# Performance work log

Hardware: AMD Instinct MI355X
Metric: run time of the kernel (lower is better)

Reference implementation:

```python
"""Two-layer hybrid decoder trunk with parallel head groups (Hymba-style).

Each layer: x <- x + W_out[ concat( gMLP-chunk-group(h), HGRN2-group(h) ) ],  h = RMSNorm(x)
            x <- x + squared-ReLU MLP(RMSNorm(x))
followed by one final RMSNorm.

Inputs : x (BATCH, SEQ, D_MODEL) float32 plus per-layer parameters stacked on a leading DEPTH axis.
Output : (BATCH, SEQ, D_MODEL).
"""
import jax, jax.numpy as jnp
from jax import lax

D_MODEL = 1024
BATCH = 4
SEQ = 4096
DEPTH = 2

D_MIX = D_MODEL
D_A = D_MIX // 2
D_B = D_MIX - D_A
A_GROUPS = 4
A_GROUP_DIM = D_A // A_GROUPS
A_CHUNK = 128
B_HEADS = 4
B_HEAD_DIM = D_B // B_HEADS
B_CHUNK = 64
D_IN = 2 * D_A + 4 * D_B
D_FF = 4 * D_MODEL
EPS = 1e-6


def rms_norm(x, w):
    x32 = x.astype(jnp.float32)
    y = x32 * lax.rsqrt(jnp.mean(jnp.square(x32), axis=-1, keepdims=True) + EPS)
    return (y * w.astype(jnp.float32)).astype(x.dtype)


def group_rms_norm(x, w, groups):
    lead = x.shape[:-1]
    x32 = x.astype(jnp.float32).reshape(*lead, groups, -1)
    y = x32 * lax.rsqrt(jnp.mean(jnp.square(x32), axis=-1, keepdims=True) + EPS)
    y = y.reshape(*lead, -1) * w.astype(jnp.float32)
    return y.astype(x.dtype)


def gmlp_chunk_mixer(u, v, w_s, b_s, g_v, g_out):
    """Causal chunked spatial gating: y = u * (tril(W_s) v + b) within 128-position chunks.
    u, v: (B, S, D_A); w_s: (A_GROUPS, A_CHUNK, A_CHUNK); b_s: (A_GROUPS, A_CHUNK)."""
    bsz, seq, _ = u.shape
    n_chunks = seq // A_CHUNK
    v = group_rms_norm(v, g_v, A_GROUPS)
    v = v.reshape(bsz, n_chunks, A_CHUNK, A_GROUPS, A_GROUP_DIM)
    w_causal = w_s * jnp.tril(jnp.ones((A_CHUNK, A_CHUNK), w_s.dtype))
    mixed = jnp.einsum('gts,bnsgc->bntgc', w_causal, v) + b_s.T[:, :, None]
    y = u * mixed.reshape(bsz, seq, D_A)
    return group_rms_norm(y, g_out, A_GROUPS)


def hgrn2_chunkwise(q, k, v, log_f):
    """S_t = diag(f_t) S_{t-1} + k_t v_t^T,  o_t = S_t^T q_t, with k_t = 1 - f_t.
    q, k, log_f: (B, S, H, DK); v: (B, S, H, DV). Returns (B, S, H*DV) in float32."""
    bsz, seq, heads, dk = q.shape
    dv = v.shape[-1]
    n_chunks = seq // B_CHUNK

    def to_chunks(t):
        return t.reshape(bsz, n_chunks, B_CHUNK, heads, t.shape[-1]).transpose(1, 0, 3, 2, 4)

    qc, kc, vc, gc = (to_chunks(t) for t in (q, k, v, log_f))
    bc = jnp.cumsum(gc, axis=-2)
    causal = jnp.tril(jnp.ones((B_CHUNK, B_CHUNK), bool))[:, :, None]

    def step(state, inp):
        qb, kb, vb, bb = inp
        diff = bb[:, :, :, None, :] - bb[:, :, None, :, :]
        decay = jnp.exp(jnp.where(causal, diff, -jnp.inf))
        scores = jnp.einsum('bhtk,bhsk,bhtsk->bhts', qb, kb, decay)
        o_intra = jnp.einsum('bhts,bhsv->bhtv', scores, vb)
        o_inter = jnp.einsum('bhtk,bhkv->bhtv', qb * jnp.exp(bb), state)
        b_last = bb[:, :, -1, :]
        new_state = state * jnp.exp(b_last)[..., None] + jnp.einsum(
            'bhsk,bhsv->bhkv', kb * jnp.exp(b_last[:, :, None, :] - bb), vb)
        return new_state, o_intra + o_inter

    state0 = jnp.zeros((bsz, heads, dk, dv), jnp.float32)
    _, out = lax.scan(step, state0, (qc, kc, vc, bc))
    return out.transpose(1, 0, 3, 2, 4).reshape(bsz, seq, heads * dv)


def hybrid_mixer(h, w_in, w_s, b_s, g_v, g_a_out, lb, g_b_out, w_out):
    bsz, seq, _ = h.shape
    z = h @ w_in
    za_u, za_v, zq, zf, zi, zg = jnp.split(
        z, [D_A, 2 * D_A, 2 * D_A + D_B, 2 * D_A + 2 * D_B, 2 * D_A + 3 * D_B], axis=-1)

    y_a = gmlp_chunk_mixer(jax.nn.gelu(za_u), jax.nn.gelu(za_v), w_s, b_s, g_v, g_a_out)

    z32 = zf.astype(jnp.float32)
    lb32 = lb.astype(jnp.float32)
    log_f = jnp.logaddexp(jnp.log(lb32), jnp.log1p(-lb32) + jax.nn.log_sigmoid(z32))
    k = (1.0 - lb32) * jax.nn.sigmoid(-z32)
    shp = (bsz, seq, B_HEADS, B_HEAD_DIM)
    o_b = hgrn2_chunkwise(zq.astype(jnp.float32).reshape(shp), k.reshape(shp),
                          zi.astype(jnp.float32).reshape(shp), log_f.reshape(shp))
    y_b = group_rms_norm(o_b.astype(h.dtype), g_b_out, B_HEADS) * jax.nn.silu(zg)

    return jnp.concatenate([y_a, y_b], axis=-1) @ w_out


def sqrelu_mlp(h, w_up, w_down):
    return jnp.square(jax.nn.relu(h @ w_up)) @ w_down


def setup_inputs(seed: int = 0) -> dict:
    key = jax.random.key(seed)
    ks = jax.random.split(key, 16)
    nrm = jax.random.normal
    f32 = jnp.float32
    return {
        "x": nrm(ks[0], (BATCH, SEQ, D_MODEL), f32),
        "norm_mix": 1.0 + 0.02 * nrm(ks[1], (DEPTH, D_MODEL), f32),
        "w_in": nrm(ks[2], (DEPTH, D_MODEL, D_IN), f32) * D_MODEL ** -0.5,
        "spatial_w": nrm(ks[3], (DEPTH, A_GROUPS, A_CHUNK, A_CHUNK), f32) * A_CHUNK ** -0.5,
        "spatial_b": 1.0 + 0.1 * nrm(ks[4], (DEPTH, A_GROUPS, A_CHUNK), f32),
        "norm_v": 1.0 + 0.02 * nrm(ks[5], (DEPTH, D_A), f32),
        "norm_a_out": 1.0 + 0.02 * nrm(ks[6], (DEPTH, D_A), f32),
        "lower_bounds": 0.5 * nrm(ks[7], (DEPTH, D_B), f32),
        "norm_b_out": 1.0 + 0.02 * nrm(ks[8], (DEPTH, D_B), f32),
        "w_out": nrm(ks[9], (DEPTH, D_MIX, D_MODEL), f32) * D_MIX ** -0.5,
        "norm_mlp": 1.0 + 0.02 * nrm(ks[10], (DEPTH, D_MODEL), f32),
        "w_up": nrm(ks[11], (DEPTH, D_MODEL, D_FF), f32) * D_MODEL ** -0.5,
        "w_down": nrm(ks[12], (DEPTH, D_FF, D_MODEL), f32) * D_FF ** -0.5,
        "norm_final": 1.0 + 0.02 * nrm(ks[13], (D_MODEL,), f32),
    }


def reference(x, norm_mix, w_in, spatial_w, spatial_b, norm_v, norm_a_out, lower_bounds,
              norm_b_out, w_out, norm_mlp, w_up, w_down, norm_final):
    lb_all = jnp.cumsum(jax.nn.softmax(lower_bounds.astype(jnp.float32), axis=0), axis=0)
    lb_all = lb_all - lb_all[0:1]
    for l in range(DEPTH):
        h = rms_norm(x, norm_mix[l])
        x = x + hybrid_mixer(h, w_in[l], spatial_w[l], spatial_b[l], norm_v[l], norm_a_out[l],
                             lb_all[l], norm_b_out[l], w_out[l])
        h = rms_norm(x, norm_mlp[l])
        x = x + sqrelu_mlp(h, w_up[l], w_down[l])
    return rms_norm(x, norm_final)
```

## Files before the change

### kernel.hip

```cpp
#include <hip/hip_runtime.h>
#include <hip/hip_cooperative_groups.h>
#include <cstdio>
#include <cstdint>
namespace cg = cooperative_groups;
namespace pg8 {
#define PG8_LAS __attribute__((address_space(3)))
typedef unsigned short bf16_t;
typedef short bf16x8 __attribute__((ext_vector_type(8)));
typedef float f32x4 __attribute__((ext_vector_type(4)));
typedef unsigned u32x4 __attribute__((ext_vector_type(4)));
constexpr int BM = 256, BK = 64, HALF = 128, HTB = HALF * BK * 2  , STAGE_BYTES = 8 * HTB, NXCD = 8, WGM = 8;

__host__ __device__ __forceinline__ int lds_byte(int r, int c) { const int st = (r >> 4) * 2 + (c >> 5), rr = r & 15, cc = c & 31, ob = rr * 64 + cc * 2; return st * 1024 + (ob ^ (((ob >> 9) & 1) << 5)); }
__host__ __device__ __forceinline__ void stage_rc(int b, int& R, int& C) { const int st = b / 1024, sb = b % 1024, swz = sb ^ (((sb >> 9) & 1) << 5); R = (st >> 1) * 16 + swz / 64; C = (st & 1) * 32 + (swz % 64) / 2; }
__host__ __device__ __forceinline__ int perm32(int rho) { const int n = rho >> 4, i = rho & 15; return 8 * (i >> 2) + 4 * n + (i & 3); }

struct Unit { int pm, pn; };
struct Gemm { const bf16_t* A; const bf16_t* Bt; int M, N, K; };

struct StaticOrder {
    int nM, nN, nwg, G, c;
    __host__ __device__ void init(int M, int N, int G_, int c_) { nM = M / BM; nN = N / BM; nwg = nM * nN; G = G_; c = c_; }
    __host__ __device__ bool next(int i, Unit& u) const {
        const long L = (long)i * G + c; if (L >= nwg) return false;
        int wgid = (int)L; { const int q = nwg / NXCD, r = nwg % NXCD, xcd = wgid % NXCD, off = wgid / NXCD; wgid = (xcd < r ? xcd * (q + 1) : r * (q + 1) + (xcd - r) * q) + off; }
        const int nig = WGM * nN, gid = wgid / nig, fm = gid * WGM, gsz = (nM - fm) < WGM ? (nM - fm) : WGM;
        u.pm = fm + ((wgid % nig) % gsz); u.pn = (wgid % nig) / gsz; return true;
    }
    __device__ __forceinline__ void a_ready(const Unit&) const {}
    __device__ __forceinline__ void done(const Unit&) const {}
};


__device__ __forceinline__ unsigned cvt_pk_bf16(float lo, float hi) { unsigned r; asm volatile("v_cvt_pk_bf16_f32 %0, %1, %2" : "=v"(r) : "v"(lo), "v"(hi)); return r; }
__device__ __forceinline__ float sigmoidf_fast(float z) { return __builtin_amdgcn_rcpf(1.0f + __expf(-z)); }
__device__ __forceinline__ float gelu_tanh(float x) { const float t = 1.5957691216057308f * (x + 0.044715f * x * x * x); return x * sigmoidf_fast(t); }

struct EpiIn {
    static constexpr bool PERM = true, AFTER_DRAIN = false;
    const float* rowss; const float* lb; bf16_t* U; bf16_t* V; bf16_t* Q; float* LF; bf16_t* I; bf16_t* G;
    __device__ __forceinline__ void operator()(const f32x4 (&acc)[2][2][4][2], const Unit& u, int wr, int wc, int fr, int fq) const {
        const int type = u.pn >> 1;
        const int row0 = u.pm * BM + wr * 64 + fr, cs = (u.pn & 1) * 256 + wc * 32 + 8 * fq;
        if (type == 3) {
            f32x4 l0[2], l1[2];
#pragma unroll
            for (int bj = 0; bj < 2; ++bj) { l0[bj] = *(const f32x4*)(lb + cs + bj * HALF); l1[bj] = *(const f32x4*)(lb + cs + bj * HALF + 4); }
#pragma unroll
            for (int ai = 0; ai < 2; ++ai)
#pragma unroll
                for (int m = 0; m < 4; ++m) { const int row = row0 + ai * HALF + m * 16; const float r = rsqrtf(rowss[row] * (1.0f / 1024.0f) + 1e-6f);
#pragma unroll
                    for (int bj = 0; bj < 2; ++bj) { f32x4 v0 = acc[ai][bj][m][0] * r, v1 = acc[ai][bj][m][1] * r;
#pragma unroll
                        for (int j = 0; j < 4; ++j) { v0[j] = __logf(l0[bj][j] + (1.0f - l0[bj][j]) * sigmoidf_fast(v0[j])); v1[j] = __logf(l1[bj][j] + (1.0f - l1[bj][j]) * sigmoidf_fast(v1[j])); }
                        float* p = LF + (size_t)row * 512 + cs + bj * HALF; *(f32x4*)p = v0; *(f32x4*)(p + 4) = v1; } }
        } else {
            bf16_t* ob = type == 0 ? U : type == 1 ? V : type == 2 ? Q : type == 4 ? I : G;
#pragma unroll
            for (int ai = 0; ai < 2; ++ai)
#pragma unroll
                for (int m = 0; m < 4; ++m) { const int row = row0 + ai * HALF + m * 16; const float r = rsqrtf(rowss[row] * (1.0f / 1024.0f) + 1e-6f);
#pragma unroll
                    for (int bj = 0; bj < 2; ++bj) { f32x4 v0 = acc[ai][bj][m][0] * r, v1 = acc[ai][bj][m][1] * r;
                        if (type <= 1) {
#pragma unroll
                            for (int j = 0; j < 4; ++j) { v0[j] = gelu_tanh(v0[j]); v1[j] = gelu_tanh(v1[j]); } }
                        else if (type == 5) {
#pragma unroll
                            for (int j = 0; j < 4; ++j) { v0[j] = v0[j] * sigmoidf_fast(v0[j]); v1[j] = v1[j] * sigmoidf_fast(v1[j]); } }
                        u32x4 w; w.x = cvt_pk_bf16(v0[0], v0[1]); w.y = cvt_pk_bf16(v0[2], v0[3]); w.z = cvt_pk_bf16(v1[0], v1[1]); w.w = cvt_pk_bf16(v1[2], v1[3]);
                        *(u32x4*)(ob + (size_t)row * 512 + cs + bj * HALF) = w; } }
        }
    }
};
struct EpiSq {
    static constexpr bool PERM = true, AFTER_DRAIN = false;
    const float* rowss; bf16_t* O; int ldc;
    __device__ __forceinline__ void operator()(const f32x4 (&acc)[2][2][4][2], const Unit& u, int wr, int wc, int fr, int fq) const {
        const int row0 = u.pm * BM + wr * 64 + fr, col0 = u.pn * BM + wc * 32 + 8 * fq;
#pragma unroll
        for (int ai = 0; ai < 2; ++ai)
#pragma unroll
            for (int m = 0; m < 4; ++m) { const int row = row0 + ai * HALF + m * 16; const float r = rsqrtf(rowss[row] * (1.0f / 1024.0f) + 1e-6f);
#pragma unroll
                for (int bj = 0; bj < 2; ++bj) { f32x4 v0 = acc[ai][bj][m][0] * r, v1 = acc[ai][bj][m][1] * r;
#pragma unroll
                    for (int j = 0; j < 4; ++j) { const float a = fmaxf(v0[j], 0.f), b = fmaxf(v1[j], 0.f); v0[j] = a * a; v1[j] = b * b; }
                    u32x4 w; w.x = cvt_pk_bf16(v0[0], v0[1]); w.y = cvt_pk_bf16(v0[2], v0[3]); w.z = cvt_pk_bf16(v1[0], v1[1]); w.w = cvt_pk_bf16(v1[2], v1[3]);
                    *(u32x4*)(O + (size_t)row * ldc + col0 + bj * HALF) = w; } }
    }
};
struct EpiRes {
    static constexpr bool PERM = true, AFTER_DRAIN = false;
    const float* xin; float* xout; bf16_t* xb; float* ss_out;
    __device__ __forceinline__ void operator()(const f32x4 (&acc)[2][2][4][2], const Unit& u, int wr, int wc, int fr, int fq) const {
        const int row0 = u.pm * BM + wr * 64 + fr, col0 = u.pn * BM + wc * 32 + 8 * fq;
#pragma unroll
        for (int ai = 0; ai < 2; ++ai)
#pragma unroll
            for (int m = 0; m < 4; ++m) { const int row = row0 + ai * HALF + m * 16; float ss = 0.f;
#pragma unroll
                for (int bj = 0; bj < 2; ++bj) { const size_t off = (size_t)row * 1024 + col0 + bj * HALF;
                    const f32x4 a0 = *(const f32x4*)(xin + off), a1 = *(const f32x4*)(xin + off + 4);
                    const f32x4 o0 = a0 + acc[ai][bj][m][0], o1 = a1 + acc[ai][bj][m][1];
                    *(f32x4*)(xout + off) = o0; *(f32x4*)(xout + off + 4) = o1;
                    u32x4 w; w.x = cvt_pk_bf16(o0[0], o0[1]); w.y = cvt_pk_bf16(o0[2], o0[3]); w.z = cvt_pk_bf16(o1[0], o1[1]); w.w = cvt_pk_bf16(o1[2], o1[3]);
                    *(u32x4*)(xb + off) = w;
                    ss += (o0[0] * o0[0] + o0[1] * o0[1]) + (o0[2] * o0[2] + o0[3] * o0[3]) + (o1[0] * o1[0] + o1[1] * o1[1]) + (o1[2] * o1[2] + o1[3] * o1[3]); }
                ss += __shfl_xor(ss, 16); ss += __shfl_xor(ss, 32);
                if (fq == 0) atomicAdd(ss_out + row, ss); }
    }
};

template <class Epi, class Sched, bool ALIGN_EPI = false, bool SP2 = false>
__device__ __forceinline__ void gemm_phase(PG8_LAS unsigned char* lds, const Gemm g, const Sched& S, const Epi& E) {
    int tid_ = threadIdx.x; asm volatile("" : "+v"(tid_));
    const int tid = tid_, wid = __builtin_amdgcn_readfirstlane(tid >> 6), lane = tid & 63, wr = wid >> 2, wc = wid & 3, fr = lane & 15, fq = lane >> 4;
    const int K = g.K, nt = K / BK;
    unsigned voffA[2], voffB[2];
#pragma unroll
    for (int i = 0; i < 2; ++i) { int R, C; stage_rc(tid * 16 + i * 8192, R, C); const int Rb = Epi::PERM ? ((R & ~31) + perm32(R & 31)) : R;
        voffA[i] = (unsigned)(R * K + C) * 2u; voffB[i] = (unsigned)(Rb * K + C) * 2u; }
    const size_t kstep = (size_t)(BK * 2);
    const size_t hstep = (size_t)HALF * K * 2;
    const size_t tstep = 2 * hstep;
    const unsigned ldsw = (unsigned)wid * 1024u;
    const int aoff = lds_byte(wr * 64 + fr, fq * 8), boff = lds_byte(wc * 32 + fr, fq * 8);
#define PG8_SA(b, h) (((b) * 2 + (h)) * HTB)
#define PG8_SB(b, h) ((4 + (b) * 2 + (h)) * HTB)
#define PG8_STAGE(bufoff, gbase, voff) do { _Pragma("unroll") for (int _i = 0; _i < 2; ++_i) \
        __builtin_amdgcn_global_load_lds((const unsigned*)((const char*)(gbase) + (voff)[_i]), (PG8_LAS unsigned*)(lds + (bufoff) + ldsw + _i * 8192), 16, 0, 0); } while (0)
#define PG8_LDA(dst, b, h) do { _Pragma("unroll") for (int m = 0; m < 4; ++m) _Pragma("unroll") for (int k = 0; k < 2; ++k) dst[m][k] = *(const PG8_LAS bf16x8*)(lds + PG8_SA(b, h) + aoff + m * 2048 + k * 1024); } while (0)
#define PG8_LDB(dst, b, h) do { _Pragma("unroll") for (int n = 0; n < 2; ++n) _Pragma("unroll") for (int k = 0; k < 2; ++k) dst[n][k] = *(const PG8_LAS bf16x8*)(lds + PG8_SB(b, h) + boff + n * 2048 + k * 1024); } while (0)
#define PG8_MMA(ai, bj, At, Bt) do { __builtin_amdgcn_s_setprio(1); _Pragma("unroll") for (int m = 0; m < 4; ++m) _Pragma("unroll") for (int n = 0; n < 2; ++n) _Pragma("unroll") for (int k = 0; k < 2; ++k) \
        acc[ai][bj][m][n] = __builtin_amdgcn_mfma_f32_16x16x32_bf16(Bt[n][k], At[m][k], acc[ai][bj][m][n], 0, 0, 0); __builtin_amdgcn_s_setprio(0); } while (0)
#define PG8_WAIT_V(n) asm volatile("s_waitcnt vmcnt(" #n ")" ::: "memory")
#define PG8_WAIT_L(n) asm volatile("s_waitcnt lgkmcnt(" #n ")" ::: "memory")
#define PG8_BAR __builtin_amdgcn_s_barrier()
#define PG8_SCHED __builtin_amdgcn_sched_barrier(0)
    Unit cur, nxt; int ui = 0;
    if (!S.next(0, cur)) return;
    f32x4 acc[2][2][4][2];
#pragma unroll
    for (int a = 0; a < 2; ++a)
#pragma unroll
        for (int b = 0; b < 2; ++b)
#pragma unroll
            for (int m = 0; m < 4; ++m)
#pragma unroll
                for (int n = 0; n < 2; ++n) acc[a][b][m][n] = (f32x4){0.f, 0.f, 0.f, 0.f};
    bf16x8 At[4][2], B0[2][2], B1[2][2];
    const char* cA = (const char*)g.A + (size_t)cur.pm * tstep; const char* cB = (const char*)g.Bt + (size_t)cur.pn * tstep;
    S.a_ready(cur);
    if constexpr (SP2) {
        PG8_STAGE(PG8_SB(0, 0), cB, voffB); PG8_STAGE(PG8_SB(0, 1), cB + hstep, voffB); PG8_STAGE(PG8_SA(0, 0), cA, voffA); PG8_STAGE(PG8_SA(0, 1), cA + hstep, voffA);
        if (wr == 1) PG8_BAR;
        PG8_WAIT_V(2); PG8_BAR;
        PG8_STAGE(PG8_SB(1, 0), cB + kstep, voffB); PG8_STAGE(PG8_SA(1, 0), cA + kstep, voffA); PG8_STAGE(PG8_SB(1, 1), cB + hstep + kstep, voffB);
        PG8_WAIT_V(6); PG8_BAR;
    } else {
        PG8_STAGE(PG8_SB(0, 0), cB, voffB); PG8_STAGE(PG8_SA(0, 0), cA, voffA); PG8_STAGE(PG8_SB(0, 1), cB + hstep, voffB); PG8_STAGE(PG8_SA(0, 1), cA + hstep, voffA);
        if (wr == 1) PG8_BAR;
        PG8_WAIT_V(4); PG8_BAR;
        PG8_STAGE(PG8_SB(1, 0), cB + kstep, voffB); PG8_STAGE(PG8_SA(1, 0), cA + kstep, voffA); PG8_STAGE(PG8_SB(1, 1), cB + hstep + kstep, voffB);
        PG8_WAIT_V(6); PG8_BAR;
    }
    for (;;) {
        const bool has_next = S.next(ui + 1, nxt);
        const char* nA = has_next ? (const char*)g.A + (size_t)nxt.pm * tstep : cA; const char* nB = has_next ? (const char*)g.Bt + (size_t)nxt.pn * tstep : cB;
        for (int t = 0; t < nt; t += 2) {
            const bool last = (t == nt - 2);
            const char* a1 = cA + (size_t)(t + 1) * kstep;
            const char* a2 = last ? nA : cA + (size_t)(t + 2) * kstep; const char* b2 = last ? nB : cB + (size_t)(t + 2) * kstep;
            const char* a3 = a2 + kstep; const char* b3 = b2 + kstep;
            if (last && has_next) S.a_ready(nxt);
            if constexpr (SP2) {
            PG8_LDB(B0, 0, 0); PG8_LDB(B1, 0, 1); PG8_SCHED; PG8_LDA(At, 0, 0); PG8_STAGE(PG8_SA(1, 1), a1 + hstep, voffA);
            PG8_WAIT_V(8); PG8_WAIT_L(0); PG8_BAR; PG8_MMA(0, 0, At, B0); PG8_MMA(0, 1, At, B1); PG8_BAR; PG8_SCHED;
            PG8_LDA(At, 0, 1); PG8_STAGE(PG8_SB(0, 0), b2, voffB); PG8_STAGE(PG8_SB(0, 1), b2 + hstep, voffB); PG8_STAGE(PG8_SA(0, 0), a2, voffA);
            PG8_WAIT_V(8); PG8_WAIT_L(0); PG8_BAR; PG8_MMA(1, 0, At, B0); PG8_MMA(1, 1, At, B1); PG8_BAR; PG8_SCHED;
            PG8_LDB(B0, 1, 0); PG8_LDB(B1, 1, 1); PG8_SCHED; PG8_LDA(At, 1, 0); PG8_STAGE(PG8_SA(0, 1), a2 + hstep, voffA);
            PG8_WAIT_V(8); PG8_WAIT_L(0); PG8_BAR; PG8_MMA(0, 0, At, B0); PG8_MMA(0, 1, At, B1); PG8_BAR; PG8_SCHED;
            PG8_LDA(At, 1, 1); PG8_STAGE(PG8_SB(1, 0), b3, voffB); PG8_STAGE(PG8_SB(1, 1), b3 + hstep, voffB); PG8_STAGE(PG8_SA(1, 0), a3, voffA);
            PG8_WAIT_V(8); PG8_WAIT_L(0); PG8_BAR; PG8_MMA(1, 0, At, B0); PG8_MMA(1, 1, At, B1); PG8_BAR; PG8_SCHED;
            } else {
            PG8_LDB(B0, 0, 0); PG8_SCHED; PG8_LDA(At, 0, 0); PG8_STAGE(PG8_SA(1, 1), a1 + hstep, voffA);
            PG8_WAIT_L(8); PG8_BAR; PG8_WAIT_L(0); PG8_MMA(0, 0, At, B0); PG8_BAR; PG8_SCHED;
            PG8_LDB(B1, 0, 1); PG8_STAGE(PG8_SB(0, 0), b2, voffB);
            PG8_BAR; PG8_WAIT_L(0); PG8_MMA(0, 1, At, B1); PG8_BAR;
            PG8_LDA(At, 0, 1); PG8_STAGE(PG8_SA(0, 0), a2, voffA);
            PG8_BAR; PG8_WAIT_L(0); PG8_MMA(1, 0, At, B0); PG8_BAR; PG8_SCHED;
            PG8_STAGE(PG8_SB(0, 1), b2 + hstep, voffB);
            PG8_WAIT_V(6); PG8_BAR; PG8_MMA(1, 1, At, B1); PG8_BAR;
            PG8_LDB(B0, 1, 0); PG8_SCHED; PG8_LDA(At, 1, 0); PG8_STAGE(PG8_SA(0, 1), a2 + hstep, voffA);
            PG8_WAIT_L(8); PG8_BAR; PG8_WAIT_L(0); PG8_MMA(0, 0, At, B0); PG8_BAR; PG8_SCHED;
            PG8_LDB(B1, 1, 1); PG8_STAGE(PG8_SB(1, 0), b3, voffB);
            PG8_BAR; PG8_WAIT_L(0); PG8_MMA(0, 1, At, B1); PG8_BAR;
            PG8_LDA(At, 1, 1); PG8_STAGE(PG8_SA(1, 0), a3, voffA);
            PG8_BAR; PG8_WAIT_L(0); PG8_MMA(1, 0, At, B0); PG8_BAR; PG8_SCHED;
            PG8_STAGE(PG8_SB(1, 1), b3 + hstep, voffB);
            PG8_WAIT_V(6); PG8_BAR; PG8_MMA(1, 1, At, B1); PG8_BAR;
            }
        }
        if constexpr (ALIGN_EPI) { if (wr == 0) PG8_BAR; }
        if constexpr (!Epi::AFTER_DRAIN) { E(acc, cur, wr, wc, fr, fq); S.done(cur); }
        if (!has_next) break;
#pragma unroll
        for (int a = 0; a < 2; ++a)
#pragma unroll
            for (int b = 0; b < 2; ++b)
#pragma unroll
                for (int m = 0; m < 4; ++m)
#pragma unroll
                    for (int n = 0; n < 2; ++n) acc[a][b][m][n] = (f32x4){0.f, 0.f, 0.f, 0.f};
        cur = nxt; cA = nA; cB = nB; ++ui;
        if constexpr (ALIGN_EPI) { if (wr == 1) PG8_BAR; }
    }
    PG8_WAIT_V(0);
    if constexpr (!ALIGN_EPI) { if (wr == 0) PG8_BAR; }
    PG8_BAR;
    if constexpr (Epi::AFTER_DRAIN) { E.fused(acc, cur, wr, wc, fr, fq, lds, wid, lane); S.done(cur); }
#undef PG8_SA
#undef PG8_SB
#undef PG8_STAGE
#undef PG8_LDA
#undef PG8_LDB
#undef PG8_MMA
#undef PG8_WAIT_V
#undef PG8_WAIT_L
#undef PG8_BAR
#undef PG8_SCHED
}
}

#ifndef MK_N_LAUNCHES
#define MK_N_LAUNCHES 1
#endif
#ifndef REP_MIX
#define REP_MIX 1
#endif
#ifndef REP_G13
#define REP_G13 1
#endif
#ifndef REP_SYNC
#define REP_SYNC 1
#endif
#ifndef REP_P0
#define REP_P0 1
#endif
constexpr int NWAVES = 8, NTHR = 512;
constexpr int M = 16384, D = 1024, DIN = 3072, DFF = 4096, SEQ = 4096;
constexpr int NPHASE = 14;
constexpr float EPS = 1e-6f;
constexpr size_t MiB = 1u << 20;
constexpr size_t WS_SS = 0, SS_BYTES = 5 * (size_t)M * 4;
constexpr size_t WS_BAR = 384 * 1024;
constexpr size_t CTL_ZERO_BYTES = 448 * 1024;
constexpr size_t WS_LB = 512 * 1024;
constexpr size_t WS_W = 1 * MiB, W_LAYER = 24 * MiB, W_IN = 0, W_OUT = 6 * MiB, W_UP = 8 * MiB, W_DOWN = 16 * MiB;
constexpr size_t WS_XB = 49 * MiB;
constexpr size_t WS_H = 81 * MiB;
constexpr size_t WS_U = 81 * MiB, WS_V = 97 * MiB, WS_Q = 113 * MiB, WS_LF = 129 * MiB, WS_I = 161 * MiB, WS_G = 177 * MiB, WS_Y = 193 * MiB, WS_SLOC = 225 * MiB, WS_DTOT = 241 * MiB;
constexpr size_t WS_END = 242 * MiB;
constexpr int LDS_BYTES = 147456;

#define LAS __attribute__((address_space(3)))
typedef unsigned short bf16;
typedef unsigned v4u __attribute__((ext_vector_type(4)));
typedef unsigned v2u __attribute__((ext_vector_type(2)));
typedef float f32x4 __attribute__((ext_vector_type(4)));
typedef float f32x16 __attribute__((ext_vector_type(16)));
typedef short bf16x8 __attribute__((ext_vector_type(8)));
#define LDS_WAIT() asm volatile("s_waitcnt lgkmcnt(0)" ::: "memory")
__device__ __forceinline__ unsigned pkbf(float lo, float hi) { return pg8::cvt_pk_bf16(lo, hi); }
__device__ __forceinline__ float bf_lo(unsigned w) { return __uint_as_float(w << 16); }
__device__ __forceinline__ float bf_hi(unsigned w) { return __uint_as_float(w & 0xffff0000u); }
__device__ __forceinline__ float bf1(bf16 v) { return __uint_as_float(((unsigned)v) << 16); }
__device__ __forceinline__ bf16 tobf(float f) { return (bf16)(pg8::cvt_pk_bf16(f, 0.f) & 0xffffu); }
__device__ __forceinline__ float wave_sum(float v) {
#pragma unroll
    for (int o = 1; o < 64; o <<= 1) v += __shfl_xor(v, o);
    return v;
}

__device__ __forceinline__ void p0_transpose_item(const float* W, int K, int N, bf16* WT, const float* ksc, LAS float* scr, int item, int lane) {
    const int nblk = N / 32, kb = item / nblk, nb = item % nblk, k0 = 64 * kb, n0 = 32 * nb;
    const int kr = lane >> 3, n4 = (lane & 7) * 4;
    f32x4 v[8];
#pragma unroll
    for (int i = 0; i < 8; ++i) v[i] = *(const f32x4*)(W + (size_t)(k0 + 8 * i + kr) * N + n0 + n4);
#pragma unroll
    for (int i = 0; i < 8; ++i) { const int kk = 8 * i + kr; const float s = ksc ? ksc[k0 + kk] : 1.0f; LAS float* d = scr + kk * 33 + n4;
        d[0] = v[i].x * s; d[1] = v[i].y * s; d[2] = v[i].z * s; d[3] = v[i].w * s; }
    LDS_WAIT(); asm volatile("" ::: "memory");
    const int c = lane & 7;
#pragma unroll
    for (int j = 0; j < 4; ++j) { const int n = (lane >> 3) + 8 * j; const LAS float* sp = scr + (8 * c) * 33 + n;
        v4u o; o.x = pkbf(sp[0 * 33], sp[1 * 33]); o.y = pkbf(sp[2 * 33], sp[3 * 33]); o.z = pkbf(sp[4 * 33], sp[5 * 33]); o.w = pkbf(sp[6 * 33], sp[7 * 33]);
        *(v4u*)(WT + (size_t)(n0 + n) * K + k0 + 8 * c) = o; }
    LDS_WAIT(); asm volatile("" ::: "memory");
}

struct Args { const float* in[14]; float* out; unsigned char* ws; int ph_lo, ph_hi; };

__device__ __forceinline__ void p0_prologue(const Args& a, LAS unsigned char* lds, int tid_) {
    int tid = tid_; asm volatile("" : "+v"(tid));
    const int lane = tid & 63, wave = tid >> 6;
    LAS float* scr = (LAS float*)(lds + wave * 16384);
    const int gw = blockIdx.x * NWAVES + wave, NGW = gridDim.x * NWAVES;
    constexpr int I_IN = (D / 64) * (DIN / 32), I_OUT = (D / 64) * (D / 32), I_UP = (D / 64) * (DFF / 32), I_DN = (DFF / 64) * (D / 32), I_L = I_IN + I_OUT + I_UP + I_DN;
    for (int it = gw; it < 2 * I_L; it += NGW) {
        const int l = it / I_L; int r = it % I_L;
        unsigned char* wl = a.ws + WS_W + (size_t)l * W_LAYER;
        if (r < I_IN) { p0_transpose_item(a.in[2] + (size_t)l * D * DIN, D, DIN, (bf16*)(wl + W_IN), a.in[1] + l * D, scr, r, lane); continue; } r -= I_IN;
        if (r < I_OUT) { p0_transpose_item(a.in[9] + (size_t)l * D * D, D, D, (bf16*)(wl + W_OUT), nullptr, scr, r, lane); continue; } r -= I_OUT;
        if (r < I_UP) { p0_transpose_item(a.in[11] + (size_t)l * D * DFF, D, DFF, (bf16*)(wl + W_UP), a.in[10] + l * D, scr, r, lane); continue; } r -= I_UP;
        p0_transpose_item(a.in[12] + (size_t)l * DFF * D, DFF, D, (bf16*)(wl + W_DOWN), nullptr, scr, r, lane);
    }
    bf16* XB = (bf16*)(a.ws + WS_XB); float* ss0 = (float*)(a.ws + WS_SS);
    for (int m = gw; m < M; m += NGW) {
        const f32x4* xr = (const f32x4*)(a.in[0] + (size_t)m * D) + lane; float s = 0.f;
        unsigned long long* o8 = (unsigned long long*)(XB + (size_t)m * D) + lane;
#pragma unroll
        for (int j = 0; j < 4; ++j) { const f32x4 v = xr[64 * j]; s += (v.x * v.x + v.y * v.y) + (v.z * v.z + v.w * v.w);
            o8[64 * j] = (unsigned long long)pkbf(v.x, v.y) | ((unsigned long long)pkbf(v.z, v.w) << 32); }
        s = wave_sum(s);
        if (lane == 0) ss0[m] = s;
    }
    if (blockIdx.x == 0) { float* lbv = (float*)(a.ws + WS_LB); const float* lw = a.in[7];
        for (int c = tid; c < 512; c += NTHR) { const float a0 = lw[c], a1 = lw[512 + c]; lbv[c] = 0.f; lbv[512 + c] = 1.0f / (1.0f + expf(a0 - a1)); } }
}

__device__ __forceinline__ void gmlp_item(LAS unsigned char* lds, int item, const bf16* U, const bf16* V, const float* Wsp, const float* bsp, const float* gv, const float* go, bf16* Y, int tid_) {
    int tid = tid_; asm volatile("" : "+v"(tid));
    const int g = item & 3, row0 = (item >> 2) * 128;
    const int lane = tid & 63, w = tid >> 6, r = lane & 31, hh = lane >> 5;
    LAS unsigned char* VnT = lds; LAS float* red = (LAS float*)(lds + 34816); LAS float* ssqb = (LAS float*)(lds + 38912);
    __syncthreads();
    {
        const int sp = lane, cr = w;
        const bf16* vp = V + (size_t)(row0 + 2 * sp) * 512 + g * 128 + cr * 16;
        const v4u a0 = *(const v4u*)vp, a1 = *(const v4u*)(vp + 8), b0 = *(const v4u*)(vp + 512), b1 = *(const v4u*)(vp + 520);
        float va[16], vb[16];
#pragma unroll
        for (int j = 0; j < 4; ++j) { va[2 * j] = bf_lo(a0[j]); va[2 * j + 1] = bf_hi(a0[j]); va[8 + 2 * j] = bf_lo(a1[j]); va[9 + 2 * j] = bf_hi(a1[j]);
            vb[2 * j] = bf_lo(b0[j]); vb[2 * j + 1] = bf_hi(b0[j]); vb[8 + 2 * j] = bf_lo(b1[j]); vb[9 + 2 * j] = bf_hi(b1[j]); }
        float sa = 0.f, sb = 0.f;
#pragma unroll
        for (int j = 0; j < 16; ++j) { sa += va[j] * va[j]; sb += vb[j] * vb[j]; }
        red[cr * 128 + 2 * sp] = sa; red[cr * 128 + 2 * sp + 1] = sb;
        __syncthreads();
        float ta = 0.f, tb = 0.f;
#pragma unroll
        for (int k = 0; k < 8; ++k) { ta += red[k * 128 + 2 * sp]; tb += red[k * 128 + 2 * sp + 1]; }
        const float ra = rsqrtf(ta * (1.0f / 128.0f) + EPS), rb = rsqrtf(tb * (1.0f / 128.0f) + EPS);
#pragma unroll
        for (int j = 0; j < 16; ++j) { const int c = cr * 16 + j; const float gw = gv[g * 128 + c];
            *(LAS unsigned*)(VnT + c * 272 + sp * 4) = pkbf(va[j] * ra * gw, vb[j] * rb * gw); }
    }
    __syncthreads();
    const int cb = w >> 1;
    f32x16 acc[2]; float yv[2][16];
#pragma unroll
    for (int x = 0; x < 2; ++x) {
        const int tb = (w & 1) ? (x == 0 ? 1 : 2) : (x == 0 ? 0 : 3);
        const int t = tb * 32 + r;
#pragma unroll
        for (int q = 0; q < 16; ++q) acc[x][q] = 0.f;
        const float* wrow = Wsp + (size_t)(g * 128 + t) * 128 + 8 * hh;
        const int nks = (tb + 1) * 2;
        for (int ks = 0; ks < nks; ++ks) {
            const bf16x8 af = *(const LAS bf16x8*)(VnT + (cb * 32 + r) * 272 + (ks * 16 + 8 * hh) * 2);
            const f32x4 w0 = *(const f32x4*)(wrow + ks * 16), w1 = *(const f32x4*)(wrow + ks * 16 + 4);
            const int s0 = ks * 16 + 8 * hh;
            float e[8] = {w0[0], w0[1], w0[2], w0[3], w1[0], w1[1], w1[2], w1[3]};
#pragma unroll
            for (int j = 0; j < 8; ++j) e[j] = (s0 + j <= t) ? e[j] : 0.f;
            v4u bw; bw.x = pkbf(e[0], e[1]); bw.y = pkbf(e[2], e[3]); bw.z = pkbf(e[4], e[5]); bw.w = pkbf(e[6], e[7]);
            acc[x] = __builtin_amdgcn_mfma_f32_32x32x16_bf16(af, __builtin_bit_cast(bf16x8, bw), acc[x], 0, 0, 0);
        }
        const float bias = bsp[g * 128 + t]; float ssq = 0.f;
#pragma unroll
        for (int i = 0; i < 4; ++i) { const int c = cb * 32 + 8 * i + 4 * hh;
            const v2u uw = *(const v2u*)(U + (size_t)(row0 + t) * 512 + g * 128 + c);
            const float u0 = bf_lo(uw.x), u1 = bf_hi(uw.x), u2 = bf_lo(uw.y), u3 = bf_hi(uw.y);
            yv[x][4 * i + 0] = u0 * (acc[x][4 * i + 0] + bias); yv[x][4 * i + 1] = u1 * (acc[x][4 * i + 1] + bias);
            yv[x][4 * i + 2] = u2 * (acc[x][4 * i + 2] + bias); yv[x][4 * i + 3] = u3 * (acc[x][4 * i + 3] + bias);
#pragma unroll
            for (int j = 0; j < 4; ++j) ssq += yv[x][4 * i + j] * yv[x][4 * i + j]; }
        ssq += __shfl_xor(ssq, 32);
        if (hh == 0) ssqb[cb * 128 + t] = ssq;
    }
    __syncthreads();
#pragma unroll
    for (int x = 0; x < 2; ++x) {
        const int tb = (w & 1) ? (x == 0 ? 1 : 2) : (x == 0 ? 0 : 3);
        const int t = tb * 32 + r;
        const float tot = (ssqb[t] + ssqb[128 + t]) + (ssqb[256 + t] + ssqb[384 + t]);
        const float rs = rsqrtf(tot * (1.0f / 128.0f) + EPS);
#pragma unroll
        for (int i = 0; i < 4; ++i) { const int c = cb * 32 + 8 * i + 4 * hh; const f32x4 gw = *(const f32x4*)(go + g * 128 + c);
            v2u o; o.x = pkbf(yv[x][4 * i] * rs * gw[0], yv[x][4 * i + 1] * rs * gw[1]); o.y = pkbf(yv[x][4 * i + 2] * rs * gw[2], yv[x][4 * i + 3] * rs * gw[3]);
            *(v2u*)(Y + (size_t)(row0 + t) * 1024 + g * 128 + c) = o; }
    }
}

template <bool OUT>
__device__ __forceinline__ void hgrn_item(LAS unsigned char* lds, int item, const bf16* Q, const float* LF, const bf16* I, const bf16* G, const float* gbo, float* SLOC, float* DTOT, bf16* Y, int tid_) {
    int tid = tid_; asm volatile("" : "+v"(tid));
    const int sc = item & 15, bh = item >> 4, b = bh >> 2, h = bh & 3;
    const int rowbase = b * SEQ + sc * 256;
    const int lane = tid & 63, w = tid >> 6, r = lane & 31, hh = lane >> 5;
    LAS unsigned char* Q1s = lds; LAS unsigned char* K1s = lds + 17408; LAS unsigned char* K2T = lds + 34816; LAS unsigned char* VT = lds + 53248;
    LAS unsigned char* ST = lds + 71680; LAS unsigned char* Ps = lds + 106496;
    LAS float* totb = (LAS float*)(lds + 115712); LAS float* dl = (LAS float*)(lds + 117760); LAS float* ssqb = (LAS float*)(lds + 118272);
    const int kb = w >> 1, vb0 = (w & 1) * 2;
    const int vb = w >> 1, tb = w & 1;
    f32x16 S[2];
#pragma unroll
    for (int x = 0; x < 2; ++x)
#pragma unroll
        for (int q = 0; q < 16; ++q) S[x][q] = 0.f;
    __syncthreads();
    if (OUT) {
        for (int m = 0; m < sc; ++m) {
            const float* dt = DTOT + (size_t)(bh * 16 + m) * 128; const float* sl = SLOC + (size_t)(bh * 16 + m) * 16384;
#pragma unroll
            for (int i = 0; i < 4; ++i) { const int k0 = kb * 32 + 8 * i + 4 * hh; const f32x4 d4 = *(const f32x4*)(dt + k0);
#pragma unroll
                for (int x = 0; x < 2; ++x)
#pragma unroll
                    for (int j = 0; j < 4; ++j) S[x][4 * i + j] = d4[j] * S[x][4 * i + j] + sl[(size_t)(k0 + j) * 128 + (vb0 + x) * 32 + r]; }
        }
#pragma unroll
        for (int x = 0; x < 2; ++x)
#pragma unroll
            for (int i = 0; i < 4; ++i) { v2u o; o.x = pkbf(S[x][4 * i], S[x][4 * i + 1]); o.y = pkbf(S[x][4 * i + 2], S[x][4 * i + 3]);
                *(LAS v2u*)(ST + ((vb0 + x) * 32 + r) * 272 + (kb * 32 + 8 * i + 4 * hh) * 2) = o; }
    }
    const int ch = tid & 127, part = tid >> 7;
    float btot = 0.f;
    for (int jc = 0; jc < 4; ++jc) {
        const int row0 = rowbase + jc * 64;
        float cs[16]; unsigned short iv[16], qv[16];
        {
            const size_t e0 = (size_t)(row0 + part * 16) * 512 + h * 128 + ch;
#pragma unroll
            for (int i = 0; i < 16; ++i) { cs[i] = LF[e0 + (size_t)i * 512]; iv[i] = I[e0 + (size_t)i * 512]; if (OUT) qv[i] = Q[e0 + (size_t)i * 512]; }
        }
        float lfv[16];
#pragma unroll
        for (int i = 0; i < 16; ++i) lfv[i] = cs[i];
#pragma unroll
        for (int i = 1; i < 16; ++i) cs[i] += cs[i - 1];
        totb[part * 128 + ch] = cs[15];
        __syncthreads();
        const float t0 = totb[ch], t1 = totb[128 + ch], t2 = totb[256 + ch], t3 = totb[384 + ch];
        const float off = (part > 0 ? t0 : 0.f) + (part > 1 ? t1 : 0.f) + (part > 2 ? t2 : 0.f);
        const float bl = (t0 + t1) + (t2 + t3);
        {
            unsigned k2w[8], vw[8];
#pragma unroll
            for (int i = 0; i < 16; i += 2) {
                const float b0 = off + cs[i], b1 = off + cs[i + 1];
                const float k0 = 1.0f - __expf(lfv[i]), k1 = 1.0f - __expf(lfv[i + 1]);
                k2w[i >> 1] = pkbf(k0 * __expf(bl - b0), k1 * __expf(bl - b1));
                vw[i >> 1] = (unsigned)iv[i] | ((unsigned)iv[i + 1] << 16);
                if (OUT) {
                    const float q0 = bf1(qv[i]) * __expf(b0), q1 = bf1(qv[i + 1]) * __expf(b1);
                    const float c0 = k0 * __expf(fminf(-b0, 80.f)), c1 = k1 * __expf(fminf(-b1, 80.f));
                    *(LAS bf16*)(Q1s + (part * 16 + i) * 272 + ch * 2) = tobf(q0); *(LAS bf16*)(Q1s + (part * 16 + i + 1) * 272 + ch * 2) = tobf(q1);
                    *(LAS bf16*)(K1s + (part * 16 + i) * 272 + ch * 2) = tobf(c0); *(LAS bf16*)(K1s + (part * 16 + i + 1) * 272 + ch * 2) = tobf(c1);
                }
            }
            *(LAS v4u*)(K2T + ch * 144 + part * 32) = (v4u){k2w[0], k2w[1], k2w[2], k2w[3]}; *(LAS v4u*)(K2T + ch * 144 + part * 32 + 16) = (v4u){k2w[4], k2w[5], k2w[6], k2w[7]};
            *(LAS v4u*)(VT + ch * 144 + part * 32) = (v4u){vw[0], vw[1], vw[2], vw[3]}; *(LAS v4u*)(VT + ch * 144 + part * 32 + 16) = (v4u){vw[4], vw[5], vw[6], vw[7]};
            if (part == 0) { dl[ch] = __expf(bl); btot += bl; }
        }
        __syncthreads();
        f32x16 accO;
#pragma unroll
        for (int q = 0; q < 16; ++q) accO[q] = 0.f;
        if (OUT) {
            if (w < 3) {
                const int sb = (w == 2) ? 1 : 0, tbs = (w == 0) ? 0 : 1;
                f32x16 sa;
#pragma unroll
                for (int q = 0; q < 16; ++q) sa[q] = 0.f;
#pragma unroll
                for (int ks = 0; ks < 8; ++ks) {
                    const bf16x8 af = *(const LAS bf16x8*)(K1s + (sb * 32 + r) * 272 + (ks * 16 + 8 * hh) * 2);
                    const bf16x8 bfr = *(const LAS bf16x8*)(Q1s + (tbs * 32 + r) * 272 + (ks * 16 + 8 * hh) * 2);
                    sa = __builtin_amdgcn_mfma_f32_32x32x16_bf16(af, bfr, sa, 0, 0, 0);
                }
                const int t = tbs * 32 + r;
#pragma unroll
                for (int i = 0; i < 4; ++i) { const int s0 = sb * 32 + 8 * i + 4 * hh;
                    const float p0 = (s0 + 0 <= t) ? sa[4 * i + 0] : 0.f, p1 = (s0 + 1 <= t) ? sa[4 * i + 1] : 0.f, p2 = (s0 + 2 <= t) ? sa[4 * i + 2] : 0.f, p3 = (s0 + 3 <= t) ? sa[4 * i + 3] : 0.f;
                    v2u o; o.x = pkbf(p0, p1); o.y = pkbf(p2, p3);
                    *(LAS v2u*)(Ps + t * 144 + s0 * 2) = o; }
            }
#pragma unroll
            for (int ks = 0; ks < 8; ++ks) {
                const bf16x8 af = *(const LAS bf16x8*)(ST + (vb * 32 + r) * 272 + (ks * 16 + 8 * hh) * 2);
                const bf16x8 bfr = *(const LAS bf16x8*)(Q1s + (tb * 32 + r) * 272 + (ks * 16 + 8 * hh) * 2);
                accO = __builtin_amdgcn_mfma_f32_32x32x16_bf16(af, bfr, accO, 0, 0, 0);
            }
            __syncthreads();
            const int nks = (tb + 1) * 2;
            for (int ks = 0; ks < nks; ++ks) {
                const bf16x8 af = *(const LAS bf16x8*)(VT + (vb * 32 + r) * 144 + (ks * 16 + 8 * hh) * 2);
                const bf16x8 bfr = *(const LAS bf16x8*)(Ps + (tb * 32 + r) * 144 + (ks * 16 + 8 * hh) * 2);
                accO = __builtin_amdgcn_mfma_f32_32x32x16_bf16(af, bfr, accO, 0, 0, 0);
            }
        }
        if (!OUT || jc < 3) {
#pragma unroll
            for (int i = 0; i < 4; ++i) { const f32x4 d4 = *(const LAS f32x4*)(dl + kb * 32 + 8 * i + 4 * hh);
#pragma unroll
                for (int x = 0; x < 2; ++x)
#pragma unroll
                    for (int j = 0; j < 4; ++j) S[x][4 * i + j] *= d4[j]; }
#pragma unroll
            for (int ks = 0; ks < 4; ++ks) {
                const bf16x8 af = *(const LAS bf16x8*)(K2T + (kb * 32 + r) * 144 + (ks * 16 + 8 * hh) * 2);
#pragma unroll
                for (int x = 0; x < 2; ++x) {
                    const bf16x8 bfr = *(const LAS bf16x8*)(VT + ((vb0 + x) * 32 + r) * 144 + (ks * 16 + 8 * hh) * 2);
                    S[x] = __builtin_amdgcn_mfma_f32_32x32x16_bf16(af, bfr, S[x], 0, 0, 0);
                }
            }
            if (OUT) {
#pragma unroll
                for (int x = 0; x < 2; ++x)
#pragma unroll
                    for (int i = 0; i < 4; ++i) { v2u o; o.x = pkbf(S[x][4 * i], S[x][4 * i + 1]); o.y = pkbf(S[x][4 * i + 2], S[x][4 * i + 3]);
                        *(LAS v2u*)(ST + ((vb0 + x) * 32 + r) * 272 + (kb * 32 + 8 * i + 4 * hh) * 2) = o; }
            }
        }
        if (OUT) {
            float ssq = 0.f;
#pragma unroll
            for (int q = 0; q < 16; ++q) ssq += accO[q] * accO[q];
            ssq += __shfl_xor(ssq, 32);
            if (hh == 0) ssqb[vb * 64 + tb * 32 + r] = ssq;
        }
        __syncthreads();
        if (OUT) {
            const int tl = tb * 32 + r;
            const float tot = (ssqb[tl] + ssqb[64 + tl]) + (ssqb[128 + tl] + ssqb[192 + tl]);
            const float rs = rsqrtf(tot * (1.0f / 128.0f) + EPS);
#pragma unroll
            for (int i = 0; i < 4; ++i) { const int v0 = vb * 32 + 8 * i + 4 * hh;
                const v2u gw = *(const v2u*)(G + (size_t)(row0 + tl) * 512 + h * 128 + v0); const f32x4 nw = *(const f32x4*)(gbo + h * 128 + v0);
                v2u o; o.x = pkbf(accO[4 * i] * rs * nw[0] * bf_lo(gw.x), accO[4 * i + 1] * rs * nw[1] * bf_hi(gw.x));
                o.y = pkbf(accO[4 * i + 2] * rs * nw[2] * bf_lo(gw.y), accO[4 * i + 3] * rs * nw[3] * bf_hi(gw.y));
                *(v2u*)(Y + (size_t)(row0 + tl) * 1024 + 512 + h * 128 + v0) = o; }
        }
    }
    if (!OUT) {
        float* sl = SLOC + (size_t)(bh * 16 + sc) * 16384;
#pragma unroll
        for (int x = 0; x < 2; ++x)
#pragma unroll
            for (int q = 0; q < 16; ++q) { const int k = kb * 32 + (q & 3) + 8 * (q >> 2) + 4 * hh; sl[(size_t)k * 128 + (vb0 + x) * 32 + r] = S[x][q]; }
        if (part == 0) DTOT[(size_t)(bh * 16 + sc) * 128 + ch] = __expf(btot);
    }
}

#define RLX_AGENT __ATOMIC_RELAXED, __HIP_MEMORY_SCOPE_AGENT
#define XB_TMO      128
#define XB_XCNT(j)  (256  + 64 * (j))
#define XB_XSUB(j)  (1280 + 64 * (j))
#define XB_XGEN(j)  (2304 + 64 * (j))
#define XB_TOP      3328
#define XB_TOPGEN   3392
#define XCD_BAR_WORDS 3456
#define XB_SPIN_CAP (1u << 18)

__device__ __forceinline__ unsigned xb_ld(unsigned* p)              { return __hip_atomic_load(p, __ATOMIC_RELAXED, __HIP_MEMORY_SCOPE_AGENT); }
__device__ __forceinline__ unsigned xb_add(unsigned* p, unsigned v) { return __hip_atomic_fetch_add(p, v, __ATOMIC_RELAXED, __HIP_MEMORY_SCOPE_AGENT); }
__device__ __forceinline__ unsigned xb_xcc_id() { return (unsigned)__builtin_amdgcn_s_getreg((3 << 11) | 20) & 0xFu; }
#define XB_SPIN(cond, bar) do { unsigned _sp = 0; while (cond) { __builtin_amdgcn_s_sleep(1); \
    if ((++_sp & 255u) == 0u) { if (xb_ld(&(bar)[XB_TMO])) break; if (_sp > XB_SPIN_CAP) { atomicAdd(&(bar)[XB_TMO], 1u); break; } } } } while (0)

struct XcdBarrier {
    unsigned* bar; unsigned x;
    volatile LAS unsigned* st;
};

__device__ __forceinline__ XcdBarrier xcd_barrier_post(unsigned* bar, volatile LAS unsigned* st) {
    XcdBarrier b; b.bar = bar; b.x = xb_xcc_id(); b.st = st;
    if (threadIdx.x == 0) (void)xb_add(&bar[XB_XCNT(b.x)], 1u);
    return b;
}
__device__ __forceinline__ void xcd_barrier_complete(unsigned* bar, unsigned x, unsigned& nloc, unsigned& nx) {
    const unsigned G = gridDim.x * gridDim.y * gridDim.z;
    unsigned sum, cnt, mine, sp = 0u;
    for (;;) {
        sum = 0u; cnt = 0u; mine = 0u;
#pragma unroll
        for (unsigned j = 0; j < 16; ++j) { const unsigned c = xb_ld(&bar[XB_XCNT(j)]); sum += c; cnt += (c > 0u) ? 1u : 0u; mine = (j == x) ? c : mine; }
        if (sum == G) break;
        __builtin_amdgcn_s_sleep(1);
        if ((++sp & 255u) == 0u) { if (xb_ld(&bar[XB_TMO])) break; if (sp > XB_SPIN_CAP) { atomicAdd(&bar[XB_TMO], 1u); break; } }
    }
    nloc = mine > 0u ? mine : 1u; nx = cnt > 0u ? cnt : 1u;
}

__device__ __forceinline__ void xcd_barrier(const XcdBarrier& b) {
    asm volatile("s_waitcnt vmcnt(0)" ::: "memory");
    __syncthreads();
    if (threadIdx.x == 0) {
        unsigned* bar = b.bar;
        __builtin_amdgcn_s_waitcnt(0);
        unsigned nloc = b.st[0], nx = b.st[1];
        if (nloc == 0u) { xcd_barrier_complete(bar, b.x, nloc, nx); b.st[0] = nloc; b.st[1] = nx; }
        const unsigned old = xb_add(&bar[XB_XSUB(b.x)], 1u);
        const unsigned gen = old / nloc;
        if (old + 1u == (gen + 1u) * nloc) {
            __builtin_amdgcn_fence(__ATOMIC_RELEASE, "agent");
            asm volatile("s_waitcnt vmcnt(0)" ::: "memory");
            const unsigned og = xb_add(&bar[XB_TOP], 1u);
            const unsigned tg = og / nx;
            if (og + 1u == (tg + 1u) * nx) xb_add(&bar[XB_TOPGEN], 1u);
            else XB_SPIN(xb_ld(&bar[XB_TOPGEN]) == tg, bar);
            __builtin_amdgcn_fence(__ATOMIC_ACQUIRE, "agent");
            xb_add(&bar[XB_XGEN(b.x)], 1u);
            asm volatile("s_waitcnt vmcnt(0)" ::: "memory");
        } else {
            XB_SPIN(xb_ld(&bar[XB_XGEN(b.x)]) == gen, bar);
            __builtin_amdgcn_fence(__ATOMIC_ACQUIRE, "agent");
            asm volatile("s_waitcnt vmcnt(0)" ::: "memory");
        }
    }
    __syncthreads();
}

__global__ void __launch_bounds__(NTHR, 2) fwd_megakernel(Args a) {
    extern __shared__ __attribute__((aligned(16))) unsigned char lds_raw[];
    LAS unsigned char* lds = (LAS unsigned char*)lds_raw;
    cg::grid_group grid = cg::this_grid();
    const int tid = threadIdx.x, G_ = gridDim.x;
    const int lo = a.ph_lo, hi = a.ph_hi;
    unsigned char* ws = a.ws;
#define IN(k) (lo <= (k) && (k) < hi)
#define SEAM(k) do { if (IN(k) && IN((k) + 1)) { for (int rs_ = 0; rs_ < REP_SYNC; ++rs_) { xcd_barrier(bar); } } } while (0)
    volatile LAS unsigned* bst = (volatile LAS unsigned*)(lds + 131072 + 256);
    if (tid < 4) bst[tid] = 0u;
    __syncthreads();
    XcdBarrier bar = xcd_barrier_post((unsigned*)(ws + WS_BAR), bst);
    if (a.ph_lo < 0) grid.sync();
    float* rowss = (float*)(ws + WS_SS);
    bf16* XB = (bf16*)(ws + WS_XB); bf16* HB = (bf16*)(ws + WS_H);
    bf16* Ub = (bf16*)(ws + WS_U); bf16* Vb = (bf16*)(ws + WS_V); bf16* Qb = (bf16*)(ws + WS_Q); float* LFb = (float*)(ws + WS_LF); bf16* Ib = (bf16*)(ws + WS_I); bf16* Gb = (bf16*)(ws + WS_G);
    bf16* Yb = (bf16*)(ws + WS_Y); float* SLOC = (float*)(ws + WS_SLOC); float* DTOT = (float*)(ws + WS_DTOT);

#ifndef SKIP_P0
    if (IN(0)) { for (int rp_ = 0; rp_ < REP_P0; ++rp_) { p0_prologue(a, lds, tid); __syncthreads(); } }
#endif
    SEAM(0);
    for (int l = 0; l < 2; ++l) {
        const int p = 1 + 6 * l;
        unsigned char* wl = ws + WS_W + (size_t)l * W_LAYER;
#ifndef SKIP_G1
        if (IN(p)) for (int rg_ = 0; rg_ < REP_G13; ++rg_) {
            pg8::Gemm g{XB, (const bf16*)(wl + W_IN), M, DIN, D}; pg8::StaticOrder S; S.init(M, DIN, G_, (int)blockIdx.x);
            pg8::EpiIn E{rowss + (size_t)(2 * l) * M, (const float*)(ws + WS_LB) + l * 512, Ub, Vb, Qb, LFb, Ib, Gb};
            pg8::gemm_phase<pg8::EpiIn, pg8::StaticOrder, true, true>(lds, g, S, E);
        }
#endif
        SEAM(p);
#ifndef SKIP_MIX1
        if (IN(p + 1)) for (int rm_ = 0; rm_ < REP_MIX; ++rm_) {
            for (int it = blockIdx.x; it < 256; it += G_)
                hgrn_item<false>(lds, it, Qb, LFb, Ib, Gb, a.in[8] + l * 512, SLOC, DTOT, Yb, tid);
            for (int it = blockIdx.x; it < 512; it += G_)
                gmlp_item(lds, it, Ub, Vb, a.in[3] + (size_t)l * 4 * 128 * 128, a.in[4] + l * 512, a.in[5] + l * 512, a.in[6] + l * 512, Yb, tid);
            __syncthreads();
        }
#endif
        SEAM(p + 1);
#ifndef SKIP_MIX2
        if (IN(p + 2)) for (int rm_ = 0; rm_ < REP_MIX; ++rm_) {
            for (int it = blockIdx.x; it < 256; it += G_)
                hgrn_item<true>(lds, it, Qb, LFb, Ib, Gb, a.in[8] + l * 512, SLOC, DTOT, Yb, tid);
            __syncthreads();
        }
#endif
        SEAM(p + 2);
#ifndef SKIP_G2
        if (IN(p + 3)) {
            pg8::Gemm g{Yb, (const bf16*)(wl + W_OUT), M, D, D}; pg8::StaticOrder S; S.init(M, D, G_, (int)blockIdx.x);
            pg8::EpiRes E{l == 0 ? a.in[0] : a.out, a.out, XB, rowss + (size_t)(2 * l + 1) * M};
            pg8::gemm_phase<pg8::EpiRes, pg8::StaticOrder, false, true>(lds, g, S, E);
        }
#endif
        SEAM(p + 3);
#ifndef SKIP_G3
        if (IN(p + 4)) for (int rg_ = 0; rg_ < REP_G13; ++rg_) {
            pg8::Gemm g{XB, (const bf16*)(wl + W_UP), M, DFF, D}; pg8::StaticOrder S; S.init(M, DFF, G_, (int)blockIdx.x);
            pg8::EpiSq E{rowss + (size_t)(2 * l + 1) * M, HB, DFF};
            pg8::gemm_phase<pg8::EpiSq, pg8::StaticOrder, true, true>(lds, g, S, E);
        }
#endif
        SEAM(p + 4);
#ifndef SKIP_G4
        if (IN(p + 5)) {
            pg8::Gemm g{HB, (const bf16*)(wl + W_DOWN), M, D, DFF}; pg8::StaticOrder S; S.init(M, D, G_, (int)blockIdx.x);
            pg8::EpiRes E{a.out, a.out, XB, rowss + (size_t)(2 * l + 2) * M};
            pg8::gemm_phase<pg8::EpiRes, pg8::StaticOrder, false, true>(lds, g, S, E);
        }
#endif
        SEAM(p + 5);
    }
    if (IN(13)) {
        const int lane = tid & 63, wave = tid >> 6; const float* ssf = rowss + (size_t)4 * M; const f32x4* nf = (const f32x4*)a.in[13] + lane;
        for (int m = blockIdx.x * NWAVES + wave; m < M; m += G_ * NWAVES) {
            const float rs = rsqrtf(ssf[m] * (1.0f / 1024.0f) + EPS);
            f32x4* xr = (f32x4*)(a.out + (size_t)m * D) + lane;
#pragma unroll
            for (int j = 0; j < 4; ++j) { const f32x4 v = xr[64 * j]; xr[64 * j] = v * rs * nf[64 * j]; }
        }
    }
#undef IN
#undef SEAM
}

extern "C" void kernel_launch(void* const* d_in, const int* in_sizes, int n_in, void* d_out, int out_size, void* d_ws, size_t ws_size, hipStream_t stream) {
    static int grid = 0;
    if (grid == 0) {
        if (n_in != 14 || in_sizes[0] != M * D || out_size != M * D || ws_size < WS_END) { fprintf(stderr, "kernel_launch: unexpected shapes (n_in %d, in0 %d, out %d, ws %zu)\n", n_in, n_in > 0 ? in_sizes[0] : -1, out_size, ws_size); grid = -1; return; }
        int dev = 0, cus = 0, per_cu = 0;
        if (hipGetDevice(&dev) != hipSuccess || hipDeviceGetAttribute(&cus, hipDeviceAttributeMultiprocessorCount, dev) != hipSuccess) { grid = -1; return; }
        if (hipFuncSetAttribute((const void*)fwd_megakernel, hipFuncAttributeMaxDynamicSharedMemorySize, LDS_BYTES) != hipSuccess) { fprintf(stderr, "kernel_launch: hipFuncSetAttribute failed\n"); grid = -1; return; }
        if (hipOccupancyMaxActiveBlocksPerMultiprocessor(&per_cu, (const void*)fwd_megakernel, NTHR, LDS_BYTES) != hipSuccess || per_cu < 1) { fprintf(stderr, "kernel_launch: occupancy query reports %d blocks per CU\n", per_cu); (void)hipGetLastError(); grid = -1; return; }
        grid = cus;
    }
    if (grid < 0) return;
    (void)hipMemsetAsync((char*)d_ws + WS_SS, 0, CTL_ZERO_BYTES, stream);
    Args a{};
    for (int i = 0; i < 14; ++i) a.in[i] = (const float*)d_in[i];
    a.out = (float*)d_out; a.ws = (unsigned char*)d_ws;
#if MK_N_LAUNCHES == 1
    a.ph_lo = 0; a.ph_hi = NPHASE;
    void* args[] = {&a};
    hipError_t e = hipLaunchCooperativeKernel((const void*)fwd_megakernel, dim3(grid), dim3(NTHR), args, LDS_BYTES, stream);
    if (e != hipSuccess) fprintf(stderr, "kernel_launch: cooperative launch failed: %s (grid %d)\n", hipGetErrorString(e), grid);
#else
    for (int ph = 0; ph < NPHASE; ++ph) { a.ph_lo = ph; a.ph_hi = ph + 1; hipLaunchKernelGGL(fwd_megakernel, dim3(grid), dim3(NTHR), LDS_BYTES, stream, a); }
#endif
}
```

Measured before the change: 1.167 ms.

## Stage causal spatial weights in LDS per group and prefetch next HGRN chunk

The gMLP item now stages the tril-masked bf16 spatial weight matrix for a group into LDS once, and only restages when the group changes. The MFMA loop then reads B fragments from LDS instead of reloading fp32 weights from global memory and masking and converting them on every k-step. Separately, the HGRN item loads the next 64-row chunk's log-forget, input and query values into registers while the current chunk's MFMA work runs. This costs extra LDS and register pressure, and the restage only pays off if a block sees the same group on consecutive items.

Measured after the change: 1.152 ms. No clear change (-1.3%).

```diff
diff --git a/kernel.hip b/kernel.hip
--- a/kernel.hip
+++ b/kernel.hip
@@ -332,9 +332,20 @@
         for (int c = tid; c < 512; c += NTHR) { const float a0 = lw[c], a1 = lw[512 + c]; lbv[c] = 0.f; lbv[512 + c] = 1.0f / (1.0f + expf(a0 - a1)); } }
 }
 
+__device__ __forceinline__ void gmlp_stage_w(LAS unsigned char* lds, const float* Wsp, int g, int tid_) {
+    int tid = tid_; asm volatile("" : "+v"(tid));
+    LAS unsigned char* WL = lds + 40960;
+    __syncthreads();
+#pragma unroll
+    for (int i = 0; i < 8; ++i) { const int idx = tid + 512 * i, t = idx >> 5, c4 = (idx & 31) * 4;
+        const f32x4 v = *(const f32x4*)(Wsp + (size_t)(g * 128 + t) * 128 + c4);
+        v2u o; o.x = pkbf(c4 <= t ? v.x : 0.f, c4 + 1 <= t ? v.y : 0.f); o.y = pkbf(c4 + 2 <= t ? v.z : 0.f, c4 + 3 <= t ? v.w : 0.f);
+        *(LAS v2u*)(WL + t * 272 + c4 * 2) = o; }
+}
 __device__ __forceinline__ void gmlp_item(LAS unsigned char* lds, int item, const bf16* U, const bf16* V, const float* Wsp, const float* bsp, const float* gv, const float* go, bf16* Y, int tid_) {
     int tid = tid_; asm volatile("" : "+v"(tid));
     const int g = item & 3, row0 = (item >> 2) * 128;
+    const LAS unsigned char* WL = lds + 40960;
     const int lane = tid & 63, w = tid >> 6, r = lane & 31, hh = lane >> 5;
     LAS unsigned char* VnT = lds; LAS float* red = (LAS float*)(lds + 34816); LAS float* ssqb = (LAS float*)(lds + 38912);
     __syncthreads();
@@ -368,17 +379,11 @@
         const int t = tb * 32 + r;
 #pragma unroll
         for (int q = 0; q < 16; ++q) acc[x][q] = 0.f;
-        const float* wrow = Wsp + (size_t)(g * 128 + t) * 128 + 8 * hh;
         const int nks = (tb + 1) * 2;
         for (int ks = 0; ks < nks; ++ks) {
             const bf16x8 af = *(const LAS bf16x8*)(VnT + (cb * 32 + r) * 272 + (ks * 16 + 8 * hh) * 2);
-            const f32x4 w0 = *(const f32x4*)(wrow + ks * 16), w1 = *(const f32x4*)(wrow + ks * 16 + 4);
-            const int s0 = ks * 16 + 8 * hh;
-            float e[8] = {w0[0], w0[1], w0[2], w0[3], w1[0], w1[1], w1[2], w1[3]};
-#pragma unroll
-            for (int j = 0; j < 8; ++j) e[j] = (s0 + j <= t) ? e[j] : 0.f;
-            v4u bw; bw.x = pkbf(e[0], e[1]); bw.y = pkbf(e[2], e[3]); bw.z = pkbf(e[4], e[5]); bw.w = pkbf(e[6], e[7]);
-            acc[x] = __builtin_amdgcn_mfma_f32_32x32x16_bf16(af, __builtin_bit_cast(bf16x8, bw), acc[x], 0, 0, 0);
+            const bf16x8 bw = *(const LAS bf16x8*)(WL + t * 272 + (ks * 16 + 8 * hh) * 2);
+            acc[x] = __builtin_amdgcn_mfma_f32_32x32x16_bf16(af, bw, acc[x], 0, 0, 0);
         }
         const float bias = bsp[g * 128 + t]; float ssq = 0.f;
 #pragma unroll
@@ -441,17 +446,17 @@
     }
     const int ch = tid & 127, part = tid >> 7;
     float btot = 0.f;
+    float nlf[16]; unsigned short niv[16], nqv[16];
+    {
+        const size_t e0 = (size_t)(rowbase + part * 16) * 512 + h * 128 + ch;
+#pragma unroll
+        for (int i = 0; i < 16; ++i) { nlf[i] = LF[e0 + (size_t)i * 512]; niv[i] = I[e0 + (size_t)i * 512]; if (OUT) nqv[i] = Q[e0 + (size_t)i * 512]; }
+    }
     for (int jc = 0; jc < 4; ++jc) {
         const int row0 = rowbase + jc * 64;
-        float cs[16]; unsigned short iv[16], qv[16];
-        {
-            const size_t e0 = (size_t)(row0 + part * 16) * 512 + h * 128 + ch;
-#pragma unroll
-            for (int i = 0; i < 16; ++i) { cs[i] = LF[e0 + (size_t)i * 512]; iv[i] = I[e0 + (size_t)i * 512]; if (OUT) qv[i] = Q[e0 + (size_t)i * 512]; }
-        }
-        float lfv[16];
-#pragma unroll
-        for (int i = 0; i < 16; ++i) lfv[i] = cs[i];
+        float cs[16], lfv[16]; unsigned short iv[16], qv[16];
+#pragma unroll
+        for (int i = 0; i < 16; ++i) { cs[i] = nlf[i]; lfv[i] = nlf[i]; iv[i] = niv[i]; if (OUT) qv[i] = nqv[i]; }
 #pragma unroll
         for (int i = 1; i < 16; ++i) cs[i] += cs[i - 1];
         totb[part * 128 + ch] = cs[15];
@@ -479,6 +484,11 @@
             if (part == 0) { dl[ch] = __expf(bl); btot += bl; }
         }
         __syncthreads();
+        if (jc < 3) {
+            const size_t e0 = (size_t)(row0 + 64 + part * 16) * 512 + h * 128 + ch;
+#pragma unroll
+            for (int i = 0; i < 16; ++i) { nlf[i] = LF[e0 + (size_t)i * 512]; niv[i] = I[e0 + (size_t)i * 512]; if (OUT) nqv[i] = Q[e0 + (size_t)i * 512]; }
+        }
         f32x16 accO;
 #pragma unroll
         for (int q = 0; q < 16; ++q) accO[q] = 0.f;
@@ -676,8 +686,11 @@
         if (IN(p + 1)) for (int rm_ = 0; rm_ < REP_MIX; ++rm_) {
             for (int it = blockIdx.x; it < 256; it += G_)
                 hgrn_item<false>(lds, it, Qb, LFb, Ib, Gb, a.in[8] + l * 512, SLOC, DTOT, Yb, tid);
-            for (int it = blockIdx.x; it < 512; it += G_)
+            int gl = -1;
+            for (int it = blockIdx.x; it < 512; it += G_) {
+                if ((it & 3) != gl) { gl = it & 3; gmlp_stage_w(lds, a.in[3] + (size_t)l * 4 * 128 * 128, gl, tid); }
                 gmlp_item(lds, it, Ub, Vb, a.in[3] + (size_t)l * 4 * 128 * 128, a.in[4] + l * 512, a.in[5] + l * 512, a.in[6] + l * 512, Yb, tid);
+            }
             __syncthreads();
         }
 #endif
```
